# Kernel optimization log

Measured on AMD Instinct MI355X. Metric: run time of the kernel, lower is better.

## Reference

```python
"""Hybrid autoregressive decoder trunk: 2 layers (interleaved + parallel hybrid).

Layer i (pre-RMSNorm before every sub-layer, plain residual adds):
  h += 0.5 * SwiGLU_pre(norm(h))
  h += Mixer_i(norm(h))
       even i: one combined input projection -> [dilated sliding-window attention heads (rotary) | short gated conv channels]
               -> concatenation -> one output projection
       odd i : S5 diagonal complex state-space layer (MIMO groups of 16 channels, 64-dim state) + GLU output
  h += 0.5 * SwiGLU_post(norm(h))
final RMSNorm.

Inputs: x (BATCH, SEQ, D_MODEL) float32 plus the weights built in setup_inputs().
Output: (BATCH, SEQ, D_MODEL).
"""
import math
import jax, jax.numpy as jnp
from jax import lax

D_MODEL = 2048
BATCH = 16
SEQ = 2048
DEPTH = 2

MIX_WIDTH = D_MODEL
HEAD_DIM = 128
ATT_WIDTH = MIX_WIDTH // 2
ATT_HEADS = ATT_WIDTH // HEAD_DIM
DILATED_PATTERN = ((128, 1), (512, 4), (2048, 16))
CONV_CHANNELS = MIX_WIDTH - ATT_WIDTH
CONV_K = 3
IN_WIDTH = 3 * ATT_WIDTH + 3 * CONV_CHANNELS
D_FF = 256 * ((8 * D_MODEL // 3 + 255) // 256)
S5_GROUP = 16
S5_STATE = 64
S5_GROUPS = D_MODEL // S5_GROUP
ROPE_THETA = 10000.0
RMS_EPS = 1e-6
NEG_INF = -1e30
N_AB = (DEPTH + 1) // 2
N_C = DEPTH // 2


def rmsnorm(x, g):
    xf = x.astype(jnp.float32)
    y = xf * lax.rsqrt(jnp.mean(xf * xf, axis=-1, keepdims=True) + RMS_EPS)
    return (y * g.astype(jnp.float32)).astype(x.dtype)


def swiglu(x, w1, w3, w2):
    return (jax.nn.silu(x @ w1) * (x @ w3)) @ w2


def rope_tables(seq):
    half = HEAD_DIM // 2
    inv = ROPE_THETA ** (-jnp.arange(0, half, dtype=jnp.float32) * 2.0 / HEAD_DIM)
    ang = jnp.arange(seq, dtype=jnp.float32)[:, None] * inv[None, :]
    return jnp.cos(ang), jnp.sin(ang)


def apply_rope(t, cos, sin):
    half = HEAD_DIM // 2
    tf = t.astype(jnp.float32)
    t1, t2 = tf[..., :half], tf[..., half:]
    c, s = cos[:, None, :], sin[:, None, :]
    return jnp.concatenate([t1 * c - t2 * s, t2 * c + t1 * s], axis=-1)


def dilated_branch(q, k, v, window, dilation):
    '''Causal dilated sliding-window attention for one (window, dilation) pair.
    Query at position t attends to t, t-d, t-2d, ..., t-window (those >= 0).
    Keys are gathered by stride: the sequence is split into `dilation` residue
    classes (positions i*d + r); inside a class the pattern is a stride-1 band of
    L = window/d previous entries, evaluated as banded blocks of L queries against
    (previous block, current block).
    q, k, v: (B, S, H, Dh) float32 (q pre-scaled). Returns out (B,S,H,Dh) normalised
    by its own softmax denominator and lse = max + log(denominator) (B,S,H).'''
    bsz, seq, nh, dh = q.shape
    L = window // dilation
    n = seq // dilation
    nb = -(-n // L)
    pad = nb * L - n

    def to_blocks(t):
        t = t.reshape(bsz, n, dilation, nh, dh).transpose(0, 2, 1, 3, 4)
        t = jnp.pad(t, ((0, 0), (0, 0), (0, pad), (0, 0), (0, 0)))
        return t.reshape(bsz, dilation, nb, L, nh, dh)

    def with_prev(t):
        prev = jnp.pad(t, ((0, 0), (0, 0), (1, 0), (0, 0), (0, 0), (0, 0)))[:, :, :-1]
        return jnp.concatenate([prev, t], axis=3)

    qb = to_blocks(q)
    kw = with_prev(to_blocks(k))
    vw = with_prev(to_blocks(v))
    s = jnp.einsum('bgnqhd,bgnkhd->bghnqk', qb, kw)
    qi = jnp.arange(L)[:, None]
    kj = jnp.arange(2 * L)[None, :]
    dist = qi + L - kj
    band = (dist >= 0) & (dist <= L)
    kpos = jnp.arange(nb)[:, None, None] * L + kj[None] - L
    valid = band[None] & (kpos >= 0)
    s = jnp.where(valid, s, NEG_INF)
    m = jnp.max(s, axis=-1, keepdims=True)
    p = jnp.exp(s - m)
    denom = jnp.sum(p, axis=-1)
    o = jnp.einsum('bghnqk,bgnkhd->bgnqhd', p, vw)
    denom_t = denom.transpose(0, 1, 3, 4, 2)
    o = o / denom_t[..., None]
    lse = m[..., 0].transpose(0, 1, 3, 4, 2) + jnp.log(denom_t)

    def from_blocks(t):
        t = t.reshape((bsz, dilation, nb * L) + t.shape[4:])[:, :, :n]
        t = jnp.moveaxis(t, 1, 2)
        return t.reshape((bsz, seq) + t.shape[3:])

    return from_blocks(o), from_blocks(lse)


def mixer_attn_conv(h, w_in, conv_w, w_out, cos, sin):
    '''Parallel head groups: dilated attention (8 heads) | short gated conv (1024 ch).'''
    bsz, seq, _ = h.shape
    proj = h @ w_in
    a = ATT_WIDTH
    c = CONV_CHANNELS
    q, k, v, gate_b, gate_c, x_in = jnp.split(
        proj, [a, 2 * a, 3 * a, 3 * a + c, 3 * a + 2 * c], axis=-1)
    q = apply_rope(q.reshape(bsz, seq, ATT_HEADS, HEAD_DIM), cos, sin) * (HEAD_DIM ** -0.5)
    k = apply_rope(k.reshape(bsz, seq, ATT_HEADS, HEAD_DIM), cos, sin)
    v = v.reshape(bsz, seq, ATT_HEADS, HEAD_DIM).astype(jnp.float32)
    outs, lses = [], []
    for window, dilation in DILATED_PATTERN:
        o_i, l_i = dilated_branch(q, k, v, window, dilation)
        outs.append(o_i)
        lses.append(l_i)
    wts = jax.nn.softmax(jnp.stack(lses, axis=0), axis=0)
    att = jnp.einsum('nbsh,nbshd->bshd', wts, jnp.stack(outs, axis=0))
    att = att.reshape(bsz, seq, ATT_WIDTH).astype(h.dtype)
    u = gate_c * x_in
    conv = lax.conv_general_dilated(
        u, conv_w[:, None, :], window_strides=(1,), padding=[(CONV_K - 1, 0)],
        dimension_numbers=('NWC', 'WIO', 'NWC'), feature_group_count=CONV_CHANNELS)
    sc = gate_b * conv
    return jnp.concatenate([att, sc], axis=-1) @ w_out


def mixer_s5(u, lam_re, lam_im, log_dt, b_re, b_im, c_re, c_im, d_skip, w_a, w_b):
    '''S5 layer: per group of 16 channels one 64-dim complex diagonal state (MIMO),
    ZOH discretisation, associative scan over positions, y = Re(C s) + D u,
    then GELU and GLU output map.'''
    bsz, seq, dm = u.shape
    uf = u.astype(jnp.float32).reshape(bsz, seq, S5_GROUPS, S5_GROUP)
    lr = lam_re.astype(jnp.float32)
    li = lam_im.astype(jnp.float32)
    dt = jnp.exp(log_dt.astype(jnp.float32))[:, None]
    mag = jnp.exp(lr * dt)
    ar = mag * jnp.cos(li * dt)
    ai = mag * jnp.sin(li * dt)
    den = lr * lr + li * li
    fr = ((ar - 1.0) * lr + ai * li) / den
    fi = (ai * lr - (ar - 1.0) * li) / den
    br = b_re.astype(jnp.float32)
    bi = b_im.astype(jnp.float32)
    bbar_re = fr[..., None] * br - fi[..., None] * bi
    bbar_im = fr[..., None] * bi + fi[..., None] * br
    bu_re = jnp.einsum('bsgc,gpc->bsgp', uf, bbar_re)
    bu_im = jnp.einsum('bsgc,gpc->bsgp', uf, bbar_im)
    a_re = jnp.broadcast_to(ar[None, None], (1, seq, S5_GROUPS, S5_STATE))
    a_im = jnp.broadcast_to(ai[None, None], (1, seq, S5_GROUPS, S5_STATE))

    def combine(e1, e2):
        a1r, a1i, b1r, b1i = e1
        a2r, a2i, b2r, b2i = e2
        return (a2r * a1r - a2i * a1i,
                a2r * a1i + a2i * a1r,
                a2r * b1r - a2i * b1i + b2r,
                a2r * b1i + a2i * b1r + b2i)

    _, _, s_re, s_im = lax.associative_scan(combine, (a_re, a_im, bu_re, bu_im), axis=1)
    y = (jnp.einsum('bsgp,gcp->bsgc', s_re, c_re.astype(jnp.float32))
         - jnp.einsum('bsgp,gcp->bsgc', s_im, c_im.astype(jnp.float32)))
    y = y + d_skip.astype(jnp.float32).reshape(S5_GROUPS, S5_GROUP) * uf
    y = jax.nn.gelu(y.reshape(bsz, seq, dm)).astype(u.dtype)
    return (y @ w_a) * jax.nn.sigmoid(y @ w_b)


def setup_inputs(seed: int = 0) -> dict:
    key = jax.random.key(seed)
    ks = jax.random.split(key, 24)
    f32 = jnp.float32
    nrm = lambda k, shape, scale: jax.random.normal(k, shape, f32) * scale
    x = jax.random.normal(ks[0], (BATCH, SEQ, D_MODEL), f32)
    ln_ffn_pre = 1.0 + nrm(ks[1], (DEPTH, D_MODEL), 0.01)
    ln_mix = 1.0 + nrm(ks[2], (DEPTH, D_MODEL), 0.01)
    ln_ffn_post = 1.0 + nrm(ks[3], (DEPTH, D_MODEL), 0.01)
    ln_final = 1.0 + nrm(ks[4], (D_MODEL,), 0.01)
    ffn_w1 = nrm(ks[5], (DEPTH, 2, D_MODEL, D_FF), D_MODEL ** -0.5)
    ffn_w3 = nrm(ks[6], (DEPTH, 2, D_MODEL, D_FF), D_MODEL ** -0.5)
    ffn_w2 = nrm(ks[7], (DEPTH, 2, D_FF, D_MODEL), D_FF ** -0.5)
    ab_w_in = nrm(ks[8], (N_AB, D_MODEL, IN_WIDTH), D_MODEL ** -0.5)
    ab_conv_w = nrm(ks[9], (N_AB, CONV_K, CONV_CHANNELS), CONV_K ** -0.5)
    ab_w_out = nrm(ks[10], (N_AB, MIX_WIDTH, D_MODEL), MIX_WIDTH ** -0.5)
    s5_lambda_re = -0.5 + nrm(ks[11], (N_C, S5_GROUPS, S5_STATE), 0.01)
    s5_lambda_im = (math.pi * jnp.arange(S5_STATE, dtype=f32))[None, None, :] + nrm(
        ks[12], (N_C, S5_GROUPS, S5_STATE), 0.01)
    s5_log_dt = jax.random.uniform(ks[13], (N_C, S5_GROUPS), f32,
                                   minval=math.log(1e-3), maxval=math.log(1e-1))
    s5_b_re = nrm(ks[14], (N_C, S5_GROUPS, S5_STATE, S5_GROUP), (2 * S5_GROUP) ** -0.5)
    s5_b_im = nrm(ks[15], (N_C, S5_GROUPS, S5_STATE, S5_GROUP), (2 * S5_GROUP) ** -0.5)
    s5_c_re = nrm(ks[16], (N_C, S5_GROUPS, S5_GROUP, S5_STATE), (2 * S5_STATE) ** -0.5)
    s5_c_im = nrm(ks[17], (N_C, S5_GROUPS, S5_GROUP, S5_STATE), (2 * S5_STATE) ** -0.5)
    s5_d = nrm(ks[18], (N_C, D_MODEL), 1.0)
    s5_glu_wa = nrm(ks[19], (N_C, D_MODEL, D_MODEL), D_MODEL ** -0.5)
    s5_glu_wb = nrm(ks[20], (N_C, D_MODEL, D_MODEL), D_MODEL ** -0.5)
    return {'x': x, 'ln_ffn_pre': ln_ffn_pre, 'ln_mix': ln_mix, 'ln_ffn_post': ln_ffn_post,
            'ln_final': ln_final, 'ffn_w1': ffn_w1, 'ffn_w3': ffn_w3, 'ffn_w2': ffn_w2,
            'ab_w_in': ab_w_in, 'ab_conv_w': ab_conv_w, 'ab_w_out': ab_w_out,
            's5_lambda_re': s5_lambda_re, 's5_lambda_im': s5_lambda_im, 's5_log_dt': s5_log_dt,
            's5_b_re': s5_b_re, 's5_b_im': s5_b_im, 's5_c_re': s5_c_re, 's5_c_im': s5_c_im,
            's5_d': s5_d, 's5_glu_wa': s5_glu_wa, 's5_glu_wb': s5_glu_wb}


def reference(x, ln_ffn_pre, ln_mix, ln_ffn_post, ln_final, ffn_w1, ffn_w3, ffn_w2,
              ab_w_in, ab_conv_w, ab_w_out, s5_lambda_re, s5_lambda_im, s5_log_dt,
              s5_b_re, s5_b_im, s5_c_re, s5_c_im, s5_d, s5_glu_wa, s5_glu_wb):
    cos, sin = rope_tables(x.shape[1])
    h = x
    for i in range(DEPTH):
        h = h + 0.5 * swiglu(rmsnorm(h, ln_ffn_pre[i]), ffn_w1[i, 0], ffn_w3[i, 0], ffn_w2[i, 0])
        u = rmsnorm(h, ln_mix[i])
        j = i // 2
        if i % 2 == 0:
            h = h + mixer_attn_conv(u, ab_w_in[j], ab_conv_w[j], ab_w_out[j], cos, sin)
        else:
            h = h + mixer_s5(u, s5_lambda_re[j], s5_lambda_im[j], s5_log_dt[j],
                             s5_b_re[j], s5_b_im[j], s5_c_re[j], s5_c_im[j],
                             s5_d[j], s5_glu_wa[j], s5_glu_wb[j])
        h = h + 0.5 * swiglu(rmsnorm(h, ln_ffn_post[i]), ffn_w1[i, 1], ffn_w3[i, 1], ffn_w2[i, 1])
    return rmsnorm(h, ln_final)
```

## Files before the change

### kernel.hip

```cpp
#include <hip/hip_runtime.h>
#include <hip/hip_cooperative_groups.h>
#include <cstdio>
#include <cstdint>
namespace cg = cooperative_groups;
namespace pg8 {
#define PG8_LAS __attribute__((address_space(3)))
typedef unsigned short bf16_t;
typedef short bf16x8 __attribute__((ext_vector_type(8)));
typedef float f32x4 __attribute__((ext_vector_type(4)));
typedef unsigned u32x4 __attribute__((ext_vector_type(4)));
constexpr int BM = 256, BK = 64, HALF = 128, HTB = HALF * BK * 2  , STAGE_BYTES = 8 * HTB, NXCD = 8, WGM = 8;

__host__ __device__ __forceinline__ int lds_byte(int r, int c) { const int st = (r >> 4) * 2 + (c >> 5), rr = r & 15, cc = c & 31, ob = rr * 64 + cc * 2; return st * 1024 + (ob ^ (((ob >> 9) & 1) << 5)); }
__host__ __device__ __forceinline__ void stage_rc(int b, int& R, int& C) { const int st = b / 1024, sb = b % 1024, swz = sb ^ (((sb >> 9) & 1) << 5); R = (st >> 1) * 16 + swz / 64; C = (st & 1) * 32 + (swz % 64) / 2; }
__host__ __device__ __forceinline__ int perm32(int rho) { const int n = rho >> 4, i = rho & 15; return 8 * (i >> 2) + 4 * n + (i & 3); }

struct Unit { int pm, pn; };
struct Gemm { const bf16_t* A; const bf16_t* Bt; int M, N, K; };

struct StaticOrder {
    int nM, nN, nwg, G, c, rev, wgm;
    __host__ __device__ void init(int M, int N, int G_, int c_, int rev_ = 0, int wgm_ = WGM) { nM = M / BM; nN = N / BM; nwg = nM * nN; G = G_; c = c_; rev = (rev_ && nwg % G_ == 0) ? 1 : 0; wgm = wgm_; }
    __host__ __device__ bool next(int i, Unit& u) const {
        const int nr = nwg / G; if (rev) { if (i >= nr) return false; i = nr - 1 - i; }
        const long L = (long)i * G + c; if (L >= nwg) return false;
        int wgid = (int)L; { const int q = nwg / NXCD, r = nwg % NXCD, xcd = wgid % NXCD, off = wgid / NXCD; wgid = (xcd < r ? xcd * (q + 1) : r * (q + 1) + (xcd - r) * q) + off; }
        const int nig = wgm * nN, gid = wgid / nig, fm = gid * wgm, gsz = (nM - fm) < wgm ? (nM - fm) : wgm;
        u.pm = fm + ((wgid % nig) % gsz); u.pn = (wgid % nig) / gsz; return true;
    }
    __device__ __forceinline__ void a_ready(const Unit&) const {}
    __device__ __forceinline__ void done(const Unit&) const {}
};

__device__ __forceinline__ unsigned cvt_pk_bf16(float lo, float hi) { unsigned r; asm volatile("v_cvt_pk_bf16_f32 %0, %1, %2" : "=v"(r) : "v"(lo), "v"(hi)); return r; }
typedef unsigned u32x2 __attribute__((ext_vector_type(2)));
typedef float f32x2_t __attribute__((ext_vector_type(2))); typedef __bf16 bf16x2_t __attribute__((ext_vector_type(2)));
__device__ __forceinline__ unsigned cvtpk(float lo, float hi) { f32x2_t v = {lo, hi}; bf16x2_t b = __builtin_convertvector(v, bf16x2_t); return __builtin_bit_cast(unsigned, b); }
__device__ __forceinline__ float sigmoid_f(float x) { return __builtin_amdgcn_rcpf(1.0f + __builtin_amdgcn_exp2f(-1.4426950408889634f * x)); }
__device__ __forceinline__ float rs_of(float ss) { return __builtin_amdgcn_rsqf(ss * (1.0f / 2048.0f) + 1e-6f); }
__device__ __forceinline__ u32x4 pack8(const f32x4& a, const f32x4& b) { u32x4 w; w.x = cvtpk(a[0], a[1]); w.y = cvtpk(a[2], a[3]); w.z = cvtpk(b[0], b[1]); w.w = cvtpk(b[2], b[3]); return w; }

struct EpiSwiGLU {
    static constexpr bool PERM = true, AFTER_DRAIN = false;
    bf16_t* O; int ldc; const float* SS;
    __device__ __forceinline__ void operator()(const f32x4 (&acc)[2][2][4][2], const Unit& u, int wr, int wc, int fr, int fq) const {
        const int row0 = u.pm * BM + wr * 64 + fr, col0 = u.pn * HALF + wc * 32 + 8 * fq;
#pragma unroll
        for (int ai = 0; ai < 2; ++ai)
#pragma unroll
            for (int m = 0; m < 4; ++m) { const int row = row0 + ai * HALF + m * 16; bf16_t* rowp = O + (size_t)row * ldc + col0;
                const float rs = rs_of(SS[row]);
                f32x4 v[2];
#pragma unroll
                for (int n = 0; n < 2; ++n)
#pragma unroll
                    for (int j = 0; j < 4; ++j) { const float a = acc[ai][0][m][n][j] * rs, b = acc[ai][1][m][n][j] * rs; v[n][j] = a * sigmoid_f(a) * b; }
                *(u32x4*)rowp = pack8(v[0], v[1]); }
    }
};
template <bool NEXT> struct EpiResid {
    static constexpr bool PERM = false, AFTER_DRAIN = false;
    const float* Hin; float* H; int ldc; float scale; const float* gamma; bf16_t* XNo; float* SSo;
    __device__ __forceinline__ void operator()(const f32x4 (&acc)[2][2][4][2], const Unit& u, int wr, int wc, int fr, int fq) const {
        const int row0 = u.pm * BM + wr * 64 + fr, col0 = u.pn * BM + wc * 32 + 4 * fq;
        f32x4 gv[2][2];
        if (NEXT) {
#pragma unroll
            for (int bj = 0; bj < 2; ++bj)
#pragma unroll
                for (int n = 0; n < 2; ++n) gv[bj][n] = *(const f32x4*)(gamma + col0 + bj * HALF + n * 16); }
#pragma unroll
        for (int ai = 0; ai < 2; ++ai)
#pragma unroll
          for (int mh = 0; mh < 2; ++mh) {
            f32x4 hv[2][2][2];
#pragma unroll
            for (int m2 = 0; m2 < 2; ++m2)
#pragma unroll
                for (int bj = 0; bj < 2; ++bj)
#pragma unroll
                    for (int n = 0; n < 2; ++n) hv[m2][bj][n] = *(const f32x4*)(Hin + (size_t)(row0 + ai * HALF + (2 * mh + m2) * 16) * ldc + col0 + bj * HALF + n * 16);
#pragma unroll
            for (int m2 = 0; m2 < 2; ++m2) { const int m = 2 * mh + m2; const int row = row0 + ai * HALF + m * 16; float* rowp = H + (size_t)row * ldc + col0; float ss = 0.f;
#pragma unroll
                for (int bj = 0; bj < 2; ++bj)
#pragma unroll
                    for (int n = 0; n < 2; ++n) { const f32x4 v = hv[m2][bj][n] + scale * acc[ai][bj][m][n]; *(f32x4*)(rowp + bj * HALF + n * 16) = v;
                        if (NEXT) { ss += (v[0] * v[0] + v[1] * v[1]) + (v[2] * v[2] + v[3] * v[3]); const f32x4 w = v * gv[bj][n];
                            u32x2 o; o.x = cvtpk(w[0], w[1]); o.y = cvtpk(w[2], w[3]); *(u32x2*)(XNo + (size_t)row * ldc + col0 + bj * HALF + n * 16) = o; } }
                if (NEXT) { ss += __shfl_xor(ss, 16); ss += __shfl_xor(ss, 32); if (fq == 0) unsafeAtomicAdd(SSo + row, ss); } }
            asm volatile("" ::: "memory"); }
    }
};
struct EpiGLU {
    static constexpr bool PERM = false, AFTER_DRAIN = false;
    float* H; int ldc; const float* gamma; bf16_t* XNo; float* SSo;
    __device__ __forceinline__ void operator()(const f32x4 (&acc)[2][2][4][2], const Unit& u, int wr, int wc, int fr, int fq) const {
        const int row0 = u.pm * BM + wr * 64 + fr, col0 = u.pn * HALF + wc * 32 + 4 * fq;
        f32x4 gv[2];
#pragma unroll
        for (int n = 0; n < 2; ++n) gv[n] = *(const f32x4*)(gamma + col0 + n * 16);
#pragma unroll
        for (int ai = 0; ai < 2; ++ai) {
            f32x4 hv[4][2];
#pragma unroll
            for (int m = 0; m < 4; ++m)
#pragma unroll
                for (int n = 0; n < 2; ++n) hv[m][n] = *(const f32x4*)(H + (size_t)(row0 + ai * HALF + m * 16) * ldc + col0 + n * 16);
#pragma unroll
            for (int m = 0; m < 4; ++m) { const int row = row0 + ai * HALF + m * 16; float* rowp = H + (size_t)row * ldc + col0; float ss = 0.f;
#pragma unroll
                for (int n = 0; n < 2; ++n) { f32x4 v = hv[m][n];
#pragma unroll
                    for (int j = 0; j < 4; ++j) v[j] += acc[ai][0][m][n][j] * sigmoid_f(acc[ai][1][m][n][j]);
                    *(f32x4*)(rowp + n * 16) = v; ss += (v[0] * v[0] + v[1] * v[1]) + (v[2] * v[2] + v[3] * v[3]); const f32x4 w = v * gv[n];
                    u32x2 o; o.x = cvtpk(w[0], w[1]); o.y = cvtpk(w[2], w[3]); *(u32x2*)(XNo + (size_t)row * ldc + col0 + n * 16) = o; }
                ss += __shfl_xor(ss, 16); ss += __shfl_xor(ss, 32); if (fq == 0) unsafeAtomicAdd(SSo + row, ss); }
            asm volatile("" ::: "memory"); }
    }
};
struct EpiInProj {
    static constexpr bool PERM = true, AFTER_DRAIN = false;
    bf16_t *Q, *K, *V, *GB, *U; const float* cs;
    float qscale; const float* SS;
    __device__ __forceinline__ void operator()(const f32x4 (&acc)[2][2][4][2], const Unit& u, int wr, int wc, int fr, int fq) const {
        const int row0 = u.pm * BM + wr * 64 + fr;
        if (u.pn < 8) {
            bf16_t* dst = u.pn < 4 ? Q : K; const float sc = u.pn < 4 ? qscale : 1.0f;
            const int head = 2 * (u.pn & 3) + (wc >> 1), j0 = 32 * (wc & 1) + 8 * fq;
#pragma unroll
            for (int ai = 0; ai < 2; ++ai)
#pragma unroll
                for (int m = 0; m < 4; ++m) { const int row = row0 + ai * HALF + m * 16, pos = row & 2047; const float rsc = rs_of(SS[row]) * sc;
                    const f32x4* cp = (const f32x4*)(cs + pos * 64 + j0); const f32x4* sp = (const f32x4*)(cs + 2048 * 64 + pos * 64 + j0);
                    f32x4 o1[2], o2[2];
#pragma unroll
                    for (int n = 0; n < 2; ++n) { const f32x4 c = cp[n], s = sp[n], t1 = acc[ai][0][m][n], t2 = acc[ai][1][m][n];
                        o1[n] = (t1 * c - t2 * s) * rsc; o2[n] = (t2 * c + t1 * s) * rsc; }
                    bf16_t* rowp = dst + (size_t)row * 1024 + head * 128 + j0;
                    *(u32x4*)rowp = pack8(o1[0], o1[1]); *(u32x4*)(rowp + 64) = pack8(o2[0], o2[1]);
                    asm volatile("" ::: "memory"); }
        } else if (u.pn < 16) {
            bf16_t* dst = u.pn < 12 ? V : GB; const int col0 = (u.pn & 3) * BM + wc * 32 + 8 * fq;
#pragma unroll
            for (int ai = 0; ai < 2; ++ai)
#pragma unroll
                for (int m = 0; m < 4; ++m) { const int row = row0 + ai * HALF + m * 16; bf16_t* rowp = dst + (size_t)row * 1024 + col0; const float rs = rs_of(SS[row]);
#pragma unroll
                    for (int bj = 0; bj < 2; ++bj) *(u32x4*)(rowp + bj * HALF) = pack8(acc[ai][bj][m][0] * rs, acc[ai][bj][m][1] * rs); }
        } else {
            const int col0 = (u.pn - 16) * HALF + wc * 32 + 8 * fq;
#pragma unroll
            for (int ai = 0; ai < 2; ++ai)
#pragma unroll
                for (int m = 0; m < 4; ++m) { const int row = row0 + ai * HALF + m * 16; bf16_t* rowp = U + (size_t)row * 1024 + col0; const float rs = rs_of(SS[row]), rs2 = rs * rs;
                    *(u32x4*)rowp = pack8(acc[ai][0][m][0] * acc[ai][1][m][0] * rs2, acc[ai][0][m][1] * acc[ai][1][m][1] * rs2); }
        }
    }
};
template <class Epi, class Sched, bool ALIGN_EPI = false, bool SP2 = false>
__device__ __forceinline__ void gemm_phase(PG8_LAS unsigned char* lds, const Gemm g, const Sched& S, const Epi& E) {
    const int tid = threadIdx.x, wid = __builtin_amdgcn_readfirstlane(tid >> 6), lane = tid & 63, wr = wid >> 2, wc = wid & 3, fr = lane & 15, fq = lane >> 4;
    const int K = g.K, nt = K / BK;
    unsigned voffA[2], voffB[2];
#pragma unroll
    for (int i = 0; i < 2; ++i) { int R, C; stage_rc(tid * 16 + i * 8192, R, C); const int Rb = Epi::PERM ? ((R & ~31) + perm32(R & 31)) : R;
        voffA[i] = (unsigned)(R * K + C) * 2u; voffB[i] = (unsigned)(Rb * K + C) * 2u; }
    const size_t kstep = (size_t)(BK * 2);
    const size_t hstep = (size_t)HALF * K * 2;
    const size_t tstep = 2 * hstep;
    const unsigned ldsw = (unsigned)wid * 1024u;
    const int aoff = lds_byte(wr * 64 + fr, fq * 8), boff = lds_byte(wc * 32 + fr, fq * 8);
#define PG8_SA(b, h) (((b) * 2 + (h)) * HTB)
#define PG8_SB(b, h) ((4 + (b) * 2 + (h)) * HTB)
// ... 34 lines not shown
        PG8_STAGE(PG8_SB(1, 0), cB + kstep, voffB); PG8_STAGE(PG8_SA(1, 0), cA + kstep, voffA); PG8_STAGE(PG8_SB(1, 1), cB + hstep + kstep, voffB);
        PG8_WAIT_V(6); PG8_BAR;
    }
    for (;;) {
        const bool has_next = S.next(ui + 1, nxt);
        const char* nA = has_next ? (const char*)g.A + (size_t)nxt.pm * tstep : cA; const char* nB = has_next ? (const char*)g.Bt + (size_t)nxt.pn * tstep : cB;
        for (int t = 0; t < nt; t += 2) {
            const bool last = (t == nt - 2);
            const char* a1 = cA + (size_t)(t + 1) * kstep;
            const char* a2 = last ? nA : cA + (size_t)(t + 2) * kstep; const char* b2 = last ? nB : cB + (size_t)(t + 2) * kstep;
            const char* a3 = a2 + kstep; const char* b3 = b2 + kstep;
            if (last && has_next) S.a_ready(nxt);
            if constexpr (SP2) {
            PG8_LDB(B0, 0, 0); PG8_LDB(B1, 0, 1); PG8_SCHED; PG8_LDA(At, 0, 0); PG8_STAGE(PG8_SA(1, 1), a1 + hstep, voffA);
            PG8_WAIT_V(8); PG8_WAIT_L(0); PG8_BAR; PG8_MMA(0, 0, At, B0); PG8_MMA(0, 1, At, B1); PG8_BAR; PG8_SCHED;
            PG8_LDA(At, 0, 1); PG8_STAGE(PG8_SB(0, 0), b2, voffB); PG8_STAGE(PG8_SB(0, 1), b2 + hstep, voffB); PG8_STAGE(PG8_SA(0, 0), a2, voffA);
            PG8_WAIT_V(8); PG8_WAIT_L(0); PG8_BAR; PG8_MMA(1, 0, At, B0); PG8_MMA(1, 1, At, B1); PG8_BAR; PG8_SCHED;
            PG8_LDB(B0, 1, 0); PG8_LDB(B1, 1, 1); PG8_SCHED; PG8_LDA(At, 1, 0); PG8_STAGE(PG8_SA(0, 1), a2 + hstep, voffA);
            PG8_WAIT_V(8); PG8_WAIT_L(0); PG8_BAR; PG8_MMA(0, 0, At, B0); PG8_MMA(0, 1, At, B1); PG8_BAR; PG8_SCHED;
            PG8_LDA(At, 1, 1); PG8_STAGE(PG8_SB(1, 0), b3, voffB); PG8_STAGE(PG8_SB(1, 1), b3 + hstep, voffB); PG8_STAGE(PG8_SA(1, 0), a3, voffA);
            PG8_WAIT_V(8); PG8_WAIT_L(0); PG8_BAR; PG8_MMA(1, 0, At, B0); PG8_MMA(1, 1, At, B1); PG8_BAR; PG8_SCHED;
            } else {
            PG8_LDB(B0, 0, 0); PG8_SCHED; PG8_LDA(At, 0, 0); PG8_STAGE(PG8_SA(1, 1), a1 + hstep, voffA);
            PG8_WAIT_L(8); PG8_BAR; PG8_WAIT_L(0); PG8_MMA(0, 0, At, B0); PG8_BAR; PG8_SCHED;
            PG8_LDB(B1, 0, 1); PG8_STAGE(PG8_SB(0, 0), b2, voffB);
            PG8_BAR; PG8_WAIT_L(0); PG8_MMA(0, 1, At, B1); PG8_BAR;
            PG8_LDA(At, 0, 1); PG8_STAGE(PG8_SA(0, 0), a2, voffA);
            PG8_BAR; PG8_WAIT_L(0); PG8_MMA(1, 0, At, B0); PG8_BAR; PG8_SCHED;
            PG8_STAGE(PG8_SB(0, 1), b2 + hstep, voffB);
            PG8_WAIT_V(6); PG8_BAR; PG8_MMA(1, 1, At, B1); PG8_BAR;
            PG8_LDB(B0, 1, 0); PG8_SCHED; PG8_LDA(At, 1, 0); PG8_STAGE(PG8_SA(0, 1), a2 + hstep, voffA);
            PG8_WAIT_L(8); PG8_BAR; PG8_WAIT_L(0); PG8_MMA(0, 0, At, B0); PG8_BAR; PG8_SCHED;
            PG8_LDB(B1, 1, 1); PG8_STAGE(PG8_SB(1, 0), b3, voffB);
            PG8_BAR; PG8_WAIT_L(0); PG8_MMA(0, 1, At, B1); PG8_BAR;
            PG8_LDA(At, 1, 1); PG8_STAGE(PG8_SA(1, 0), a3, voffA);
            PG8_BAR; PG8_WAIT_L(0); PG8_MMA(1, 0, At, B0); PG8_BAR; PG8_SCHED;
            PG8_STAGE(PG8_SB(1, 1), b3 + hstep, voffB);
            PG8_WAIT_V(6); PG8_BAR; PG8_MMA(1, 1, At, B1); PG8_BAR;
            }
        }
        if constexpr (ALIGN_EPI) { if (wr == 0) PG8_BAR; }
        if constexpr (!Epi::AFTER_DRAIN) { E(acc, cur, wr, wc, fr, fq); S.done(cur); }
        if (!has_next) break;
#pragma unroll
        for (int a = 0; a < 2; ++a)
#pragma unroll
            for (int b = 0; b < 2; ++b)
#pragma unroll
                for (int m = 0; m < 4; ++m)
#pragma unroll
                    for (int n = 0; n < 2; ++n) acc[a][b][m][n] = (f32x4){0.f, 0.f, 0.f, 0.f};
        cur = nxt; cA = nA; cB = nB; ++ui;
        if constexpr (ALIGN_EPI) { if (wr == 1) PG8_BAR; }
    }
    PG8_WAIT_V(0);
    if constexpr (!ALIGN_EPI) { if (wr == 0) PG8_BAR; }
    PG8_BAR;
    if constexpr (Epi::AFTER_DRAIN) { E.fused(acc, cur, wr, wc, fr, fq, lds, wid, lane); S.done(cur); }
#undef PG8_SA
#undef PG8_SB
#undef PG8_STAGE
#undef PG8_LDA
#undef PG8_LDB
#undef PG8_MMA
#undef PG8_WAIT_V
#undef PG8_WAIT_L
#undef PG8_BAR
#undef PG8_SCHED
}
}
#define LAS __attribute__((address_space(3)))
using pg8::bf16_t; using pg8::f32x4; using pg8::u32x4; using pg8::bf16x8; using pg8::cvtpk; using pg8::sigmoid_f; using pg8::rs_of;
typedef float f32x16 __attribute__((ext_vector_type(16)));
typedef float f32x2 __attribute__((ext_vector_type(2)));
typedef short s16x4 __attribute__((ext_vector_type(4)));
using pg8::u32x2;

constexpr int M_ = 32768, DM = 2048, FF = 5632, SEQ = 2048;
constexpr float RMS_EPS = 1e-6f;
constexpr size_t MiB = 1ull << 20;
constexpr size_t WS_CS = 0;
constexpr size_t WS_S5A = 1 * MiB;
constexpr size_t WS_GRP = 1 * MiB + 64 * 1024;
constexpr size_t WS_SS = 1 * MiB + 128 * 1024;
constexpr size_t WS_S5B = 2 * MiB;
constexpr size_t WS_S5C = 3 * MiB;
constexpr size_t WS_W13 = 4 * MiB;  constexpr size_t W13_SZ = (size_t)2 * FF * DM * 2;
constexpr size_t WS_W2 = WS_W13 + 4 * W13_SZ;  constexpr size_t W2_SZ = (size_t)DM * FF * 2;
constexpr size_t WS_WIN = WS_W2 + 4 * W2_SZ;
constexpr size_t WS_WOUT = WS_WIN + (size_t)6144 * DM * 2;
constexpr size_t WS_WAB = WS_WOUT + (size_t)DM * DM * 2;
constexpr size_t WS_XN = WS_WAB + (size_t)4096 * DM * 2;
constexpr size_t WS_BIG = WS_XN + (size_t)M_ * DM * 2;
constexpr size_t WS_CAT = WS_BIG + (size_t)M_ * FF * 2;
constexpr size_t WS_END = WS_CAT + (size_t)M_ * DM * 2;
constexpr size_t PROJ_SZ = (size_t)M_ * 1024 * 2;
static_assert(5 * PROJ_SZ <= (size_t)M_ * FF * 2 && WS_END <= 1024 * MiB, "d_ws map");
constexpr int LDS_BYTES = 147456;

struct Args { const float* in[21]; float* out; unsigned char* ws; };

__device__ __forceinline__ float bf_lo(unsigned u) { return __uint_as_float(u << 16); }
__device__ __forceinline__ float bf_hi(unsigned u) { return __uint_as_float(u & 0xffff0000u); }
__device__ __forceinline__ float wave_sum(float v) {
#pragma unroll
    for (int o = 1; o < 64; o <<= 1) v += __shfl_xor(v, o);
    return v;
}
#define LDS_WAIT() asm volatile("s_waitcnt lgkmcnt(0)" ::: "memory")

__device__ __forceinline__ const float* src_base(const Args& a, int seg, int n0, int& ld) {
    if (seg < 4) { const int tile = n0 >> 8, within = n0 & 255, half = within >> 7, j = tile * 128 + (within & 127);
        ld = FF; return (half ? a.in[6] : a.in[5]) + (size_t)seg * DM * FF + j; }
    if (seg < 8) { ld = DM; return a.in[7] + (size_t)(seg - 4) * FF * DM + n0; }
    if (seg == 8) { ld = 6144; const int pn = n0 >> 8, within = n0 & 255, half = within >> 7, cc = within & 127; int col;
        if (pn < 8) { const int sec = pn >> 2, head = 2 * (pn & 3) + (cc >> 6), dim = (cc & 63) + 64 * half; col = sec * 1024 + head * 128 + dim; }
        else if (pn < 16) col = n0;
        else col = (half ? 5120 : 4096) + (pn - 16) * 128 + cc;
        return a.in[8] + col; }
    if (seg == 9) { ld = DM; return a.in[10] + n0; }
    { const int tile = n0 >> 8, within = n0 & 255, half = within >> 7, j = tile * 128 + (within & 127); ld = DM; return (half ? a.in[20] : a.in[19]) + j; }
}
__device__ __forceinline__ void transpose_item(const float* W, int ld, bf16_t* WT, int K, int n0, int k0, LAS float* scr, int lane) {
#pragma unroll 8
    for (int i = 0; i < 32; ++i) { const int kk = 2 * i + (lane >> 5); scr[kk * 33 + (lane & 31)] = W[(size_t)(k0 + kk) * ld + (lane & 31)]; }
    LDS_WAIT();
    const int c = lane & 7;
#pragma unroll
    for (int j = 0; j < 4; ++j) { const int n = (lane >> 3) + 8 * j; const LAS float* s = scr + (8 * c) * 33 + n;
        u32x4 o; o.x = cvtpk(s[0 * 33], s[1 * 33]); o.y = cvtpk(s[2 * 33], s[3 * 33]); o.z = cvtpk(s[4 * 33], s[5 * 33]); o.w = cvtpk(s[6 * 33], s[7 * 33]);
        *(u32x4*)(WT + (size_t)(n0 + n) * K + k0 + 8 * c) = o; }
    LDS_WAIT();
}
__device__ __forceinline__ void p0_weights(const Args& a, LAS unsigned char* lds, int gw, int NGW, int wave, int lane) {
    LAS float* scr = (LAS float*)(lds + wave * 8448);
    constexpr int I13 = (2 * FF / 32) * (DM / 64), I2 = (DM / 32) * (FF / 64), IIN = (6144 / 32) * (DM / 64), IOUT = (DM / 32) * (DM / 64), IAB = (4096 / 32) * (DM / 64);
    constexpr int TOTAL = 4 * I13 + 4 * I2 + IIN + IOUT + IAB;
    for (int it = gw; it < TOTAL; it += NGW) {
        int r = it, seg, rows, K; bf16_t* dst;
        if (r < 4 * I13) { seg = r / I13; r -= seg * I13; rows = 2 * FF; K = DM; dst = (bf16_t*)(a.ws + WS_W13 + (size_t)seg * W13_SZ); }
        else { r -= 4 * I13;
            if (r < 4 * I2) { const int i = r / I2; r -= i * I2; seg = 4 + i; rows = DM; K = FF; dst = (bf16_t*)(a.ws + WS_W2 + (size_t)i * W2_SZ); }
            else { r -= 4 * I2;
                if (r < IIN) { seg = 8; rows = 6144; K = DM; dst = (bf16_t*)(a.ws + WS_WIN); }
                else { r -= IIN;
                    if (r < IOUT) { seg = 9; rows = DM; K = DM; dst = (bf16_t*)(a.ws + WS_WOUT); }
                    else { r -= IOUT; seg = 10; rows = 4096; K = DM; dst = (bf16_t*)(a.ws + WS_WAB); } } } }
        const int nblk = rows / 32, nb = r % nblk, kb = r / nblk; int ld;
        const float* W = src_base(a, seg, nb * 32, ld);
        transpose_item(W, ld, dst, K, nb * 32, kb * 64, scr, lane);
    }
}
__device__ __forceinline__ void p0_tables(const Args& a, int gtid, int NT) {
    float* cs = (float*)(a.ws + WS_CS);
    for (int i = gtid; i < SEQ * 64; i += NT) { const int pos = i >> 6, j = i & 63;
        const float inv = (float)pow(10000.0, -(double)j / 64.0); const float ang = (float)pos * inv;
        cs[i] = (float)cos((double)ang); cs[SEQ * 64 + i] = (float)sin((double)ang); }
    float* A = (float*)(a.ws + WS_S5A); float* BT = (float*)(a.ws + WS_S5B); float* CT = (float*)(a.ws + WS_S5C);
    for (int i = gtid; i < 128 * 64; i += NT) { const int g = i >> 6, p = i & 63;
        const double lr = a.in[11][i], li = a.in[12][i], dt = exp((double)a.in[13][g]);
        const double mag = exp(lr * dt), ar = mag * cos(li * dt), ai = mag * sin(li * dt), den = lr * lr + li * li;
        const double fr = ((ar - 1.0) * lr + ai * li) / den, fi = (ai * lr - (ar - 1.0) * li) / den;
        A[2 * i] = (float)ar; A[2 * i + 1] = (float)ai;
        for (int c = 0; c < 16; ++c) { const double br = a.in[14][(size_t)i * 16 + c], bi = a.in[15][(size_t)i * 16 + c];
            BT[((size_t)g * 16 + c) * 128 + 2 * p] = (float)(fr * br - fi * bi); BT[((size_t)g * 16 + c) * 128 + 2 * p + 1] = (float)(fr * bi + fi * br);
            CT[((size_t)g * 128 + 2 * p) * 16 + c] = a.in[16][((size_t)g * 16 + c) * 64 + p]; CT[((size_t)g * 128 + 2 * p + 1) * 16 + c] = -a.in[17][((size_t)g * 16 + c) * 64 + p]; }
// ... 176 lines not shown
#pragma unroll
        for (int i = 0; i < 4; ++i) rsw[i] = __shfl(rsl, 4 * j4 + i);
        const bf16x8 ua = __builtin_bit_cast(bf16x8, uraw);
        f32x4 bu[8];
#pragma unroll
        for (int ct = 0; ct < 8; ++ct) bu[ct] = MFMA16(ua, bw[ct], ((f32x4){0.f, 0.f, 0.f, 0.f}));
        const f32x4 yd = MFMA16(ua, dw, ((f32x4){0.f, 0.f, 0.f, 0.f}));
#pragma unroll
        for (int i = 0; i < 4; ++i) { LAS float* w = S + (4 * j4 + i) * 132 + 8 * n16; const float q = rsw[i];
            *(LAS f32x4*)w = (f32x4){bu[0][i] * q, bu[1][i] * q, bu[2][i] * q, bu[3][i] * q}; *(LAS f32x4*)(w + 4) = (f32x4){bu[4][i] * q, bu[5][i] * q, bu[6][i] * q, bu[7][i] * q}; }
        LDS_WAIT();
#pragma unroll
        for (int tt = 0; tt < 16; ++tt) { LAS f32x2* sp = (LAS f32x2*)(S + tt * 132 + 2 * lane); const f32x2 v = *sp;
            const float nre = ar * sre - ai * sim + v.x, nim = ar * sim + ai * sre + v.y; sre = nre; sim = nim; *sp = (f32x2){sre, sim}; }
        LDS_WAIT();
        f32x4 y = {0.f, 0.f, 0.f, 0.f};
#pragma unroll
        for (int kk = 0; kk < 4; ++kk) { const f32x4 s0 = *(LAS f32x4*)(S + n16 * 132 + 32 * kk + 8 * j4), s1 = *(LAS f32x4*)(S + n16 * 132 + 32 * kk + 8 * j4 + 4);
            const bf16x8 sa = __builtin_bit_cast(bf16x8, (u32x4){cvtpk(s0[0], s0[1]), cvtpk(s0[2], s0[3]), cvtpk(s1[0], s1[1]), cvtpk(s1[2], s1[3])});
            y = MFMA16(sa, cw[kk], y); }
#pragma unroll
        for (int i = 0; i < 4; ++i) { const float v = y[i] + yd[i] * rsw[i];
            const float ge = v * sigmoid_f(1.5957691216057308f * (v + 0.044715f * v * v * v));
            YS[(4 * j4 + i) * 16 + n16] = (unsigned short)(cvtpk(ge, 0.f) & 0xffffu); }
        LDS_WAIT();
        { const u32x2 o = *(LAS u32x2*)(YS + 4 * lane);
          *(u32x2*)(Y + (row0 + (lane >> 2)) * DM + 16 * g + 4 * (lane & 3)) = o; }
        LDS_WAIT();
    }
}

__device__ __forceinline__ void group_barrier(unsigned* ctr, unsigned nmem, unsigned& phase, bool samex) {
    asm volatile("s_waitcnt vmcnt(0)" ::: "memory");
    __syncthreads();
    ++phase;
    if (threadIdx.x == 0) {
        if (!samex) { __builtin_amdgcn_fence(__ATOMIC_RELEASE, "agent"); asm volatile("s_waitcnt vmcnt(0)" ::: "memory"); }
        __hip_atomic_fetch_add(ctr, 1u, __ATOMIC_RELAXED, __HIP_MEMORY_SCOPE_AGENT);
        const unsigned want = nmem * phase;
        while (__hip_atomic_load(ctr, __ATOMIC_RELAXED, __HIP_MEMORY_SCOPE_AGENT) < want) __builtin_amdgcn_s_sleep(2);
        __builtin_amdgcn_fence(__ATOMIC_ACQUIRE, "agent");
        asm volatile("s_waitcnt vmcnt(0)" ::: "memory");
    }
    __syncthreads();
}

#ifndef REP_UP
#define REP_UP 1
#endif
#ifndef REP_DN
#define REP_DN 1
#endif
#ifndef REP_P0
#define REP_P0 1
#endif
#ifndef REP_ATT
#define REP_ATT 1
#endif
#ifndef REP_S5
#define REP_S5 1
#endif
__global__ void __launch_bounds__(512, 2) mk_fwd(Args args) {
    extern __shared__ __attribute__((aligned(16))) unsigned char lds_raw[];
    cg::grid_group grid = cg::this_grid();
    LAS unsigned char* lds = (LAS unsigned char*)lds_raw;
    const int tid = threadIdx.x, lane = tid & 63, wave = __builtin_amdgcn_readfirstlane(tid >> 6);
    const int G = gridDim.x, gw = blockIdx.x * 8 + wave, NGW = G * 8, gtid = blockIdx.x * 512 + tid, NT = G * 512;
    const int NG = (G % 8 == 0) ? 8 : 1, grp = (NG == 8) ? (int)(blockIdx.x & 7) : 0, rk = (NG == 8) ? (int)(blockIdx.x >> 3) : (int)blockIdx.x, MEM = G / NG;
    const int gwv = rk * 8 + wave, NGWV = MEM * 8, gtv = rk * 512 + tid, NTV = MEM * 512;
    const int RPG = M_ / NG, row_g = grp * RPG;
    unsigned char* ws = args.ws; float* H = args.out;
    bf16_t* XN = (bf16_t*)(ws + WS_XN); bf16_t* BIG = (bf16_t*)(ws + WS_BIG); bf16_t* CAT = (bf16_t*)(ws + WS_CAT);
    unsigned char* slice = ws + WS_BIG + (size_t)grp * ((size_t)RPG * FF * 2); const size_t PSZ = (size_t)RPG * 1024 * 2;
    bf16_t* Qb = (bf16_t*)slice - (size_t)row_g * 1024; bf16_t* Kb = (bf16_t*)(slice + PSZ) - (size_t)row_g * 1024; bf16_t* Vb = (bf16_t*)(slice + 2 * PSZ) - (size_t)row_g * 1024;
    bf16_t* GBb = (bf16_t*)(slice + 3 * PSZ) - (size_t)row_g * 1024; bf16_t* Ub = (bf16_t*)(slice + 4 * PSZ) - (size_t)row_g * 1024;
    float* LSE = (float*)(slice + 5 * PSZ) - (size_t)row_g * 8; const size_t lse_bs = (size_t)RPG * 8;
    unsigned char* xslice = ws + WS_XN + (size_t)grp * ((size_t)RPG * DM * 2);
    bf16_t* O0 = (bf16_t*)xslice - (size_t)row_g * 1024; bf16_t* O1 = (bf16_t*)(xslice + PSZ) - (size_t)row_g * 1024;

    float* SS = (float*)(ws + WS_SS);
    unsigned* gwords = (unsigned*)(ws + WS_GRP); unsigned* gctr = gwords + 64 * grp; unsigned* gmask = gwords + 1024 + 64 * grp;
    unsigned bphase = 0; bool samex = false;
    if (blockIdx.x == 0 && tid < 16) gwords[(tid >> 3) * 1024 + 64 * (tid & 7)] = 0u;
    for (int i = gtid; i < 5 * M_; i += NT) SS[M_ + i] = 0.f;
    for (int rep = 0; rep < REP_P0; ++rep) p0_weights(args, lds, gw, NGW, wave, lane);
    p0_tables(args, gtid, NT);
    first_rows(args.in[0], H, args.in[1], XN, SS, gw, NGW, lane);
    grid.sync();
    if (NG == 8 && tid == 0) __hip_atomic_fetch_or(gmask, 1u << ((unsigned)__builtin_amdgcn_s_getreg((3 << 11) | 20) & 0xFu), __ATOMIC_RELAXED, __HIP_MEMORY_SCOPE_AGENT);
#define PBAR() do { if (NG == 1) grid.sync(); else group_barrier(gctr, (unsigned)MEM, bphase, samex); } while (0)

#define FFN(l, f, ssi, NEXT, gam, sso, hin, FIRST) do { \
    { pg8::Gemm g{XN, (const bf16_t*)(ws + WS_W13 + (size_t)((l) * 2 + (f)) * W13_SZ), M_, 2 * FF, DM}; pg8::StaticOrder S; S.init(M_, 2 * FF, G, (int)blockIdx.x); \
      pg8::EpiSwiGLU E{BIG, FF, SS + (size_t)(ssi) * M_}; pg8::gemm_phase<pg8::EpiSwiGLU, pg8::StaticOrder, true, true>(lds, g, S, E); } \
    PBAR(); \
    if (FIRST) { if (NG == 8) { const unsigned mk = __hip_atomic_load(gmask, __ATOMIC_RELAXED, __HIP_MEMORY_SCOPE_AGENT); samex = (mk & (mk - 1u)) == 0u; } } \
    { pg8::Gemm g{BIG, (const bf16_t*)(ws + WS_W2 + (size_t)((l) * 2 + (f)) * W2_SZ), M_, DM, FF}; pg8::StaticOrder S; S.init(M_, DM, G, (int)blockIdx.x, 1, 4); \
      pg8::EpiResid<NEXT> E{(hin), H, DM, 0.5f, (gam), XN, SS + (size_t)(sso) * M_}; pg8::gemm_phase<pg8::EpiResid<NEXT>, pg8::StaticOrder, true, true>(lds, g, S, E); } \
    PBAR(); } while (0)

    FFN(0, 0, 0, true, args.in[2], 1, args.in[0], true);
    { pg8::Gemm g{XN, (const bf16_t*)(ws + WS_WIN), M_, 6144, DM}; pg8::StaticOrder S; S.init(M_, 6144, G, (int)blockIdx.x);
      pg8::EpiInProj E{Qb, Kb, Vb, GBb, Ub, (const float*)(ws + WS_CS), 0.08838834764831845f * 1.4426950408889634f, SS + (size_t)1 * M_};
      pg8::gemm_phase<pg8::EpiInProj, pg8::StaticOrder, true, true>(lds, g, S, E); }
    PBAR();
    { const int tpg = 24576 / NG;
      for (int tt = gwv; tt < tpg; tt += NGWV) { const int t = grp * tpg + tt; const int b = t / 1536, rem = t - b * 1536, hd = rem / 192, rem2 = rem - hd * 192, br = rem2 >> 6, idx = rem2 & 63;
          const int lg = br == 0 ? 4 : (br == 1 ? 2 : 0), tpc = 64 >> lg, r = idx / tpc, T = idx - r * tpc;
          bf16_t* OB = br == 0 ? O0 : (br == 1 ? O1 : CAT);
          attn_task(Qb, Kb, Vb, OB, br == 2 ? DM : 1024, LSE + (size_t)br * lse_bs, lds + wave * 18432, b, hd, lg, r, T, lane); }
      PBAR();
      attn_mix_conv(O0, O1, LSE, lse_bs, Ub, GBb, args.in[9], CAT, row_g, RPG, gtv, NTV); }
    PBAR();
    { pg8::Gemm g{CAT, (const bf16_t*)(ws + WS_WOUT), M_, DM, DM}; pg8::StaticOrder S; S.init(M_, DM, G, (int)blockIdx.x, 1, 4);
      pg8::EpiResid<true> E{H, H, DM, 1.0f, args.in[3], XN, SS + (size_t)2 * M_}; pg8::gemm_phase<pg8::EpiResid<true>, pg8::StaticOrder, true, true>(lds, g, S, E); }
    PBAR();
    FFN(0, 1, 2, true, args.in[1] + DM, 3, H, false);
    FFN(1, 0, 3, true, args.in[2] + DM, 4, H, false);
    { size_t z5 = 0; asm volatile("" : "+s"(z5));
      const bf16_t* xn5 = XN + z5; bf16_t* y5 = CAT + z5; const float* ss5 = SS + (size_t)4 * M_ + z5;
      const int lane5 = (int)__builtin_amdgcn_mbcnt_hi(~0u, __builtin_amdgcn_mbcnt_lo(~0u, 0u));
      const int wpg = 2048 / NG;
      for (int w = gwv; w < wpg; w += NGWV) { const int wt = grp * wpg + w; s5_task(args, xn5, ss5, y5, (LAS float*)(lds + wave * 9216), wt >> 7, wt & 127, lane5); } }
    PBAR();
    { pg8::Gemm g{CAT, (const bf16_t*)(ws + WS_WAB), M_, 4096, DM}; pg8::StaticOrder S; S.init(M_, 4096, G, (int)blockIdx.x, 1, 2);
      pg8::EpiGLU E{H, DM, args.in[3] + DM, XN, SS + (size_t)5 * M_}; pg8::gemm_phase<pg8::EpiGLU, pg8::StaticOrder, true, true>(lds, g, S, E); }
    PBAR();
    FFN(1, 1, 5, false, args.in[4], 0, H, false);
    final_norm(H, args.in[4], row_g + gwv, row_g + RPG, NGWV, lane);
}

extern "C" void kernel_launch(void* const* d_in, const int* in_sizes, int n_in, void* d_out, int out_size, void* d_ws, size_t ws_size, hipStream_t stream) {
    static int grid = 0;
    if (grid == 0) {
        if (n_in != 21 || out_size != M_ * DM || ws_size < WS_END) { fprintf(stderr, "kernel_launch: unexpected problem (n_in %d out %d ws %zu, need %zu)\n", n_in, out_size, ws_size, (size_t)WS_END); grid = -1; return; }
        int dev = 0, cus = 0, per_cu = 0;
        hipGetDevice(&dev); hipDeviceGetAttribute(&cus, hipDeviceAttributeMultiprocessorCount, dev);
        if (hipFuncSetAttribute((const void*)mk_fwd, hipFuncAttributeMaxDynamicSharedMemorySize, LDS_BYTES) != hipSuccess) { fprintf(stderr, "kernel_launch: hipFuncSetAttribute failed\n"); grid = -1; return; }
        if (hipOccupancyMaxActiveBlocksPerMultiprocessor(&per_cu, (const void*)mk_fwd, 512, LDS_BYTES) != hipSuccess || per_cu < 1) { fprintf(stderr, "kernel_launch: occupancy query says %d\n", per_cu); per_cu = 1; (void)hipGetLastError(); }
        grid = cus * per_cu;
    }
    if (grid < 0) return;
    Args a{};
    for (int i = 0; i < 21; ++i) a.in[i] = (const float*)d_in[i];
    a.out = (float*)d_out; a.ws = (unsigned char*)d_ws;
    void* kargs[] = {&a};
    hipError_t e = hipLaunchCooperativeKernel((const void*)mk_fwd, dim3(grid), dim3(512), kargs, LDS_BYTES, stream);
    if (e != hipSuccess) fprintf(stderr, "cooperative launch failed: %s (grid %d)\n", hipGetErrorString(e), grid);
}
```

Baseline: 10.03 ms.

## Fuse final RMSNorm into last FFN down-projection epilogue with per-row-block counters

Adds an EpiFinal epilogue for the last W2 GEMM. It does the residual add, accumulates row sum-of-squares with atomics, then spins on a per-row-block counter until all 64 column-tile waves have contributed. Only then does it write the normalized output, which removes the separate final_norm pass and the global barrier that sat between them. The new path runs only when the grid is 256 blocks. It relies on every tile in a row block being co-resident, because it busy-waits inside the GEMM, and it adds counter zeroing plus an extra sum-of-squares buffer.

```diff
diff --git a/kernel.hip b/kernel.hip
--- a/kernel.hip
+++ b/kernel.hip
@@ -90,6 +90,52 @@
                             u32x2 o; o.x = cvtpk(w[0], w[1]); o.y = cvtpk(w[2], w[3]); *(u32x2*)(XNo + (size_t)row * ldc + col0 + bj * HALF + n * 16) = o; } }
                 if (NEXT) { ss += __shfl_xor(ss, 16); ss += __shfl_xor(ss, 32); if (fq == 0) unsafeAtomicAdd(SSo + row, ss); } }
             asm volatile("" ::: "memory"); }
+    }
+};
+struct EpiFinal {
+    static constexpr bool PERM = false, AFTER_DRAIN = false;
+    const float* Hin; float* Out; int ldc; float scale; const float* gamma; float* SSo; unsigned* cnt;
+    __device__ __forceinline__ void operator()(const f32x4 (&acc_)[2][2][4][2], const Unit& u, int wr, int wc, int fr, int fq) const {
+        f32x4 (&acc)[2][2][4][2] = const_cast<f32x4 (&)[2][2][4][2]>(acc_);
+        const int row0 = u.pm * BM + wr * 64 + fr, col0 = u.pn * BM + wc * 32 + 4 * fq;
+#pragma unroll
+        for (int ai = 0; ai < 2; ++ai)
+#pragma unroll
+          for (int mh = 0; mh < 2; ++mh) {
+            f32x4 hv[2][2][2];
+#pragma unroll
+            for (int m2 = 0; m2 < 2; ++m2)
+#pragma unroll
+                for (int bj = 0; bj < 2; ++bj)
+#pragma unroll
+                    for (int n = 0; n < 2; ++n) hv[m2][bj][n] = *(const f32x4*)(Hin + (size_t)(row0 + ai * HALF + (2 * mh + m2) * 16) * ldc + col0 + bj * HALF + n * 16);
+#pragma unroll
+            for (int m2 = 0; m2 < 2; ++m2) { const int m = 2 * mh + m2; const int row = row0 + ai * HALF + m * 16; float ss = 0.f;
+#pragma unroll
+                for (int bj = 0; bj < 2; ++bj)
+#pragma unroll
+                    for (int n = 0; n < 2; ++n) { const f32x4 v = hv[m2][bj][n] + scale * acc[ai][bj][m][n]; acc[ai][bj][m][n] = v; ss += (v[0] * v[0] + v[1] * v[1]) + (v[2] * v[2] + v[3] * v[3]); }
+                ss += __shfl_xor(ss, 16); ss += __shfl_xor(ss, 32); if (fq == 0) unsafeAtomicAdd(SSo + row, ss); }
+            asm volatile("" ::: "memory"); }
+        asm volatile("s_waitcnt vmcnt(0)" ::: "memory");
+        unsigned* c = cnt + 64 * u.pm;
+        if (fr == 0 && fq == 0) __hip_atomic_fetch_add(c, 1u, __ATOMIC_RELAXED, __HIP_MEMORY_SCOPE_AGENT);
+        while ((unsigned)__builtin_amdgcn_readfirstlane(__hip_atomic_load(c, __ATOMIC_RELAXED, __HIP_MEMORY_SCOPE_AGENT)) < 64u) __builtin_amdgcn_s_sleep(2);
+        asm volatile("" ::: "memory");
+        f32x4 gv[2][2];
+#pragma unroll
+        for (int bj = 0; bj < 2; ++bj)
+#pragma unroll
+            for (int n = 0; n < 2; ++n) gv[bj][n] = *(const f32x4*)(gamma + col0 + bj * HALF + n * 16);
+#pragma unroll
+        for (int ai = 0; ai < 2; ++ai)
+#pragma unroll
+            for (int m = 0; m < 4; ++m) { const int row = row0 + ai * HALF + m * 16; float* rowp = Out + (size_t)row * ldc + col0;
+                const float rs = rs_of(__hip_atomic_load(SSo + row, __ATOMIC_RELAXED, __HIP_MEMORY_SCOPE_AGENT));
+#pragma unroll
+                for (int bj = 0; bj < 2; ++bj)
+#pragma unroll
+                    for (int n = 0; n < 2; ++n) *(f32x4*)(rowp + bj * HALF + n * 16) = acc[ai][bj][m][n] * rs * gv[bj][n]; }
     }
 };
 struct EpiGLU {
@@ -290,6 +336,7 @@
 constexpr size_t WS_CS = 0;
 constexpr size_t WS_S5A = 1 * MiB;
 constexpr size_t WS_GRP = 1 * MiB + 64 * 1024;
+constexpr size_t WS_PCNT = 1 * MiB + 64 * 1024 + 16 * 1024;
 constexpr size_t WS_SS = 1 * MiB + 128 * 1024;
 constexpr size_t WS_S5B = 2 * MiB;
 constexpr size_t WS_S5C = 3 * MiB;
@@ -632,7 +679,8 @@
     unsigned* gwords = (unsigned*)(ws + WS_GRP); unsigned* gctr = gwords + 64 * grp; unsigned* gmask = gwords + 1024 + 64 * grp;
     unsigned bphase = 0; bool samex = false;
     if (blockIdx.x == 0 && tid < 16) gwords[(tid >> 3) * 1024 + 64 * (tid & 7)] = 0u;
-    for (int i = gtid; i < 5 * M_; i += NT) SS[M_ + i] = 0.f;
+    for (int i = gtid; i < 6 * M_; i += NT) SS[M_ + i] = 0.f;
+    for (int i = gtid; i < 128 * 64; i += NT) ((unsigned*)(ws + WS_PCNT))[i] = 0u;
     for (int rep = 0; rep < REP_P0; ++rep) p0_weights(args, lds, gw, NGW, wave, lane);
     p0_tables(args, gtid, NT);
     first_rows(args.in[0], H, args.in[1], XN, SS, gw, NGW, lane);
@@ -676,8 +724,16 @@
     { pg8::Gemm g{CAT, (const bf16_t*)(ws + WS_WAB), M_, 4096, DM}; pg8::StaticOrder S; S.init(M_, 4096, G, (int)blockIdx.x, 1, 2);
       pg8::EpiGLU E{H, DM, args.in[3] + DM, XN, SS + (size_t)5 * M_}; pg8::gemm_phase<pg8::EpiGLU, pg8::StaticOrder, true, true>(lds, g, S, E); }
     PBAR();
-    FFN(1, 1, 5, false, args.in[4], 0, H, false);
-    final_norm(H, args.in[4], row_g + gwv, row_g + RPG, NGWV, lane);
+    if (G == 256) {
+        { pg8::Gemm g{XN, (const bf16_t*)(ws + WS_W13 + (size_t)3 * W13_SZ), M_, 2 * FF, DM}; pg8::StaticOrder S; S.init(M_, 2 * FF, G, (int)blockIdx.x);
+          pg8::EpiSwiGLU E{BIG, FF, SS + (size_t)5 * M_}; pg8::gemm_phase<pg8::EpiSwiGLU, pg8::StaticOrder, true, true>(lds, g, S, E); }
+        PBAR();
+        { pg8::Gemm g{BIG, (const bf16_t*)(ws + WS_W2 + (size_t)3 * W2_SZ), M_, DM, FF}; pg8::StaticOrder S; S.init(M_, DM, G, (int)blockIdx.x, 1, 4);
+          pg8::EpiFinal E{H, H, DM, 0.5f, args.in[4], SS + (size_t)6 * M_, (unsigned*)(ws + WS_PCNT)}; pg8::gemm_phase<pg8::EpiFinal, pg8::StaticOrder, true, true>(lds, g, S, E); }
+    } else {
+        FFN(1, 1, 5, false, args.in[4], 0, H, false);
+        final_norm(H, args.in[4], row_g + gwv, row_g + RPG, NGWV, lane);
+    }
 }
 
 extern "C" void kernel_launch(void* const* d_in, const int* in_sizes, int n_in, void* d_out, int out_size, void* d_ws, size_t ws_size, hipStream_t stream) {
```

Measured after the change: 9.889 ms. No clear change (-1.4%).
